# Kernel tuning notes

Hardware: AMD Instinct MI355X
Metric: run time of the kernel (lower is better)

Reference implementation:

```python
"""Hybrid decoder trunk: 2 pre-RMSNorm layers, each with a parallel-head-group token mixer
(dilated sliding-window ALiBi attention heads + short gated convolution channel groups,
sharing one combined input projection and one output projection), followed by a
gated MLP with a causal depthwise convolution between up-projection and activation.
A final RMSNorm closes the trunk.

Inputs:  x (BATCH, SEQ, D_MODEL) float32 plus per-layer parameters stacked on a leading DEPTH axis.
Output:  (BATCH, SEQ, D_MODEL).
"""
import jax, jax.numpy as jnp
from jax import lax

D_MODEL = 1024
BATCH = 16
SEQ = 2048
DEPTH = 2

D_MIX = D_MODEL
D_ATTN = D_MIX // 2
D_CONV = D_MIX - D_ATTN
HEAD_DIM = 64
N_HEADS = D_ATTN // HEAD_DIM
CONV_GROUP = 64
N_CONV_GROUPS = D_CONV // CONV_GROUP
DILATED_CONFIGS = ((128, 1), (512, 4), (2048, 16))
BAND_BLOCK = 128
CONV_WIDTH = 3
FFN_CONV_WIDTH = 3
D_FF = 2816
EPS = 1e-6


def rmsnorm(x, g):
    xf = x.astype(jnp.float32)
    y = xf * lax.rsqrt(jnp.mean(xf * xf, axis=-1, keepdims=True) + EPS)
    return (y * g.astype(jnp.float32)).astype(x.dtype)


def group_rmsnorm(x, g, n_groups):
    shp = x.shape
    xg = x.reshape(*shp[:-1], n_groups, shp[-1] // n_groups)
    return rmsnorm(xg, g.reshape(n_groups, -1)).reshape(shp)


def causal_dwconv(u, w):
    K = w.shape[0]
    S = u.shape[1]
    up = jnp.pad(u, ((0, 0), (K - 1, 0), (0, 0)))
    return sum(up[:, k:k + S] * w[k].astype(u.dtype) for k in range(K))


def alibi_slopes(n):
    return 2.0 ** (-8.0 * jnp.arange(1, n + 1, dtype=jnp.float32) / n)


def dilated_branch(q, k, v, slopes, window, dilation):
    """Causal dilated sliding window: query t attends to t, t-d, ..., t-window.
    q, k, v: [B, H, S, hd] float32 (q pre-scaled). Returns unnormalised output
    [B,H,S,hd], row max [B,H,S], softmax denominator [B,H,S]."""
    B, H, S, hd = q.shape
    span = window // dilation
    L = S // dilation
    nb = -(-L // BAND_BLOCK)
    Lp = nb * BAND_BLOCK

    def to_blocks(t):
        t = t.reshape(B, H, L, dilation, hd).transpose(0, 1, 3, 2, 4)
        t = jnp.pad(t, ((0, 0), (0, 0), (0, 0), (0, Lp - L), (0, 0)))
        return t.reshape(B, H, dilation, nb, BAND_BLOCK, hd)

    def with_prev(t):
        prev = jnp.pad(t, ((0, 0), (0, 0), (0, 0), (1, 0), (0, 0), (0, 0)))[:, :, :, :-1]
        return jnp.concatenate([prev, t], axis=-2)

    qb, kb, vb = to_blocks(q), to_blocks(k), to_blocks(v)
    kk, vv = with_prev(kb), with_prev(vb)
    s = jnp.einsum('bhrnqd,bhrnkd->bhrnqk', qb, kk)
    i = jnp.arange(BAND_BLOCK)[:, None]
    j = jnp.arange(2 * BAND_BLOCK)[None, :]
    dist = BAND_BLOCK + i - j
    blk = jnp.arange(nb)[:, None, None]
    valid = (dist >= 0) & (dist <= span) & ((blk > 0) | (j >= BAND_BLOCK))
    bias = -(slopes * dilation).reshape(1, H, 1, 1, 1, 1) * dist.astype(jnp.float32)
    s = jnp.where(valid, s + bias, -jnp.inf)
    m = jnp.max(s, axis=-1)
    p = jnp.exp(s - m[..., None])
    l = jnp.sum(p, axis=-1)
    o = jnp.einsum('bhrnqk,bhrnkd->bhrnqd', p, vv)

    def from_blocks(t):
        rest = t.shape[5:]
        t = t.reshape(B, H, dilation, Lp, *rest)[:, :, :, :L]
        t = jnp.moveaxis(t, 2, 3)
        return t.reshape(B, H, S, *rest)

    return from_blocks(o), from_blocks(m), from_blocks(l)


def dilated_attention(q, k, v):
    slopes = alibi_slopes(q.shape[1])
    outs = [dilated_branch(q, k, v, slopes, w, d) for (w, d) in DILATED_CONFIGS]
    m_max = jnp.max(jnp.stack([m for (_, m, _) in outs]), axis=0)
    num = sum(o * jnp.exp(m - m_max)[..., None] for (o, m, _) in outs)
    den = sum(l * jnp.exp(m - m_max) for (_, m, l) in outs)
    return num / den[..., None]


def hybrid_mixer(h, w_in, mix_conv_w, attn_out_g, conv_out_g, w_out):
    B, S, _ = h.shape
    proj = h @ w_in
    q, k, v, gate_b, gate_c, u = jnp.split(
        proj, [D_ATTN, 2 * D_ATTN, 3 * D_ATTN, 3 * D_ATTN + D_CONV, 3 * D_ATTN + 2 * D_CONV], axis=-1)

    def heads(t):
        return t.reshape(B, S, N_HEADS, HEAD_DIM).transpose(0, 2, 1, 3).astype(jnp.float32)

    attn = dilated_attention(heads(q) * (HEAD_DIM ** -0.5), heads(k), heads(v))
    attn = attn.transpose(0, 2, 1, 3).reshape(B, S, D_ATTN).astype(h.dtype)
    attn = group_rmsnorm(attn, attn_out_g, N_HEADS)

    y = gate_b * causal_dwconv(gate_c * u, mix_conv_w)
    y = group_rmsnorm(y, conv_out_g, N_CONV_GROUPS)

    return jnp.concatenate([attn, y], axis=-1) @ w_out


def conv_glu_ffn(h, ffn_up, ffn_conv_w, ffn_down):
    up = causal_dwconv(h @ ffn_up, ffn_conv_w)
    gate, val = jnp.split(up, 2, axis=-1)
    return (jax.nn.silu(gate) * val) @ ffn_down


def setup_inputs(seed: int = 0) -> dict:
    key = jax.random.key(seed)
    ks = jax.random.split(key, 12)
    f32 = jnp.float32
    n = jax.random.normal
    d_in = 3 * D_ATTN + 3 * D_CONV
    return {
        "x": n(ks[0], (BATCH, SEQ, D_MODEL), f32),
        "norm1_g": 1.0 + 0.02 * n(ks[1], (DEPTH, D_MODEL), f32),
        "w_in": n(ks[2], (DEPTH, D_MODEL, d_in), f32) * D_MODEL ** -0.5,
        "mix_conv_w": n(ks[3], (DEPTH, CONV_WIDTH, D_CONV), f32) * CONV_WIDTH ** -0.5,
        "attn_out_g": 1.0 + 0.02 * n(ks[4], (DEPTH, D_ATTN), f32),
        "conv_out_g": 1.0 + 0.02 * n(ks[5], (DEPTH, D_CONV), f32),
        "w_out": n(ks[6], (DEPTH, D_MIX, D_MODEL), f32) * D_MIX ** -0.5,
        "norm2_g": 1.0 + 0.02 * n(ks[7], (DEPTH, D_MODEL), f32),
        "ffn_up": n(ks[8], (DEPTH, D_MODEL, 2 * D_FF), f32) * D_MODEL ** -0.5,
        "ffn_conv_w": n(ks[9], (DEPTH, FFN_CONV_WIDTH, 2 * D_FF), f32) * FFN_CONV_WIDTH ** -0.5,
        "ffn_down": n(ks[10], (DEPTH, D_FF, D_MODEL), f32) * D_FF ** -0.5,
        "final_norm_g": 1.0 + 0.02 * n(ks[11], (D_MODEL,), f32),
    }


def reference(x, norm1_g, w_in, mix_conv_w, attn_out_g, conv_out_g, w_out,
              norm2_g, ffn_up, ffn_conv_w, ffn_down, final_norm_g):
    for layer in range(DEPTH):
        h = rmsnorm(x, norm1_g[layer])
        x = x + hybrid_mixer(h, w_in[layer], mix_conv_w[layer], attn_out_g[layer],
                             conv_out_g[layer], w_out[layer])
        h = rmsnorm(x, norm2_g[layer])
        x = x + conv_glu_ffn(h, ffn_up[layer], ffn_conv_w[layer], ffn_down[layer])
    return rmsnorm(x, final_norm_g)
```

## Files before the change

### kernel.hip

```cpp
#include <hip/hip_runtime.h>
#include <hip/hip_cooperative_groups.h>
#include <cstdio>
namespace cg = cooperative_groups;

#define LAS __attribute__((address_space(3)))
#define DI __device__ __forceinline__
typedef unsigned short bf16_t;
typedef short bf16x8 __attribute__((ext_vector_type(8)));
typedef short s16x4 __attribute__((ext_vector_type(4)));
typedef float f32x2 __attribute__((ext_vector_type(2)));
typedef float f32x4 __attribute__((ext_vector_type(4)));
typedef float f32x16 __attribute__((ext_vector_type(16)));
typedef unsigned u32x2 __attribute__((ext_vector_type(2)));
typedef unsigned u32x4 __attribute__((ext_vector_type(4)));
typedef __bf16 bf16v2 __attribute__((ext_vector_type(2)));

constexpr int T = 32768, SEQ = 2048, DM = 1024, DIN = 3072, DFF = 2816, DUP = 5632, NL = 2;
constexpr float EPS = 1e-6f;
constexpr int BM = 256, BK = 64, HALF = 128, HTB = HALF * BK * 2, STAGE_BYTES = 8 * HTB, NXCD = 8, WGM = 4;
constexpr int XCH_OFF = STAGE_BYTES, XB_ST_OFF = STAGE_BYTES + 2048, RST_OFF = STAGE_BYTES + 4096, LDS_BYTES = STAGE_BYTES + 4096 + 12 * 1024;
constexpr int NPHASE = 12;

constexpr size_t SZ_WIN = (size_t)DIN * DM * 2, SZ_WOUT = (size_t)DM * DM * 2, SZ_WUP = (size_t)DUP * DM * 2, SZ_WDN = (size_t)DM * DFF * 2;
constexpr size_t WS_WIN = 0, WS_WOUT = WS_WIN + NL * SZ_WIN, WS_WUP = WS_WOUT + NL * SZ_WOUT, WS_WDN = WS_WUP + NL * SZ_WUP;
// ... 93 lines not shown
            }
#pragma unroll
            for (int m = 0; m < 4; ++m) { const float q = xor16_32(sq[m]); if (fq == 0) ss[(size_t)(u.pn * 4 + wc) * T + row0 + ai * HALF + m * 16] = q; }
            asm volatile("" ::: "memory");
        }
    }
};

DI float dpp_shr1(float v) { return __int_as_float(__builtin_amdgcn_update_dpp(0, __float_as_int(v), 0x111, 0xf, 0xf, true)); }
DI float silu_mul(float g, float v) { return g * v * __builtin_amdgcn_rcpf(1.f + __builtin_amdgcn_exp2f(-1.44269504089f * g)); }

struct EpiUp {
    static constexpr bool PERM = true, ROWPERM = true;
    bf16_t* act; const float* ss; const float* cw; float* H;
    DI void operator()(f32x4 (&acc)[2][2][4][2], const Unit& u, int wr, int wc, int fr, int fq, LAS unsigned char* lds, int ui) const {
        const int row0 = u.pm * BM + wr * 128 + fr * 8;
        const int ct = wc * 32 + 8 * fq;
        {
            float s8[8];
#pragma unroll
            for (int i = 0; i < 8; ++i) s8[i] = 0.f;
#pragma unroll
            for (int pl = 0; pl < 4; ++pl) { const float* p = ss + (size_t)(4 * fq + pl) * T + row0; const f32x4 a = *(const f32x4*)p, b = *(const f32x4*)(p + 4);
#pragma unroll
                for (int i = 0; i < 4; ++i) { s8[i] += a[i]; s8[4 + i] += b[i]; } }
#pragma unroll
            for (int i = 0; i < 8; ++i) { const float rs = rsqrtf(xor16_32(s8[i]) * (1.f / DM) + EPS);
#pragma unroll
                for (int bj = 0; bj < 2; ++bj)
#pragma unroll
                    for (int n = 0; n < 2; ++n) acc[i >> 2][bj][i & 3][n] *= rs; }
        }
        LAS float* xch = (LAS float*)(lds + XCH_OFF);
        if (fr == 0 && wr == 0) {
#pragma unroll
            for (int k = 0; k < 2; ++k)
#pragma unroll
                for (int bj = 0; bj < 2; ++bj)
#pragma unroll
                    for (int n = 0; n < 2; ++n) *(f32x4*)(H + ((size_t)u.pm * 4 + k) * DUP + u.pn * BM + bj * HALF + ct + 4 * n) = acc[0][bj][k][n];
        }
        if (fr == 15) {
            if (wr == 1) {
#pragma unroll
                for (int k = 0; k < 2; ++k)
#pragma unroll
                    for (int bj = 0; bj < 2; ++bj)
#pragma unroll
                        for (int n = 0; n < 2; ++n) *(f32x4*)(H + ((size_t)u.pm * 4 + 2 + k) * DUP + u.pn * BM + bj * HALF + ct + 4 * n) = acc[1][bj][2 + k][n];
            } else {
#pragma unroll
                for (int k = 0; k < 2; ++k)
#pragma unroll
                    for (int bj = 0; bj < 2; ++bj)
#pragma unroll
                        for (int n = 0; n < 2; ++n) *(LAS f32x4*)(xch + ((wc * 4 + fq) * 2 + k) * 16 + (bj * 2 + n) * 4) = acc[1][bj][2 + k][n];
            }
        }
        asm volatile("s_waitcnt lgkmcnt(0)" ::: "memory");
        __builtin_amdgcn_s_barrier();
        asm volatile("" ::: "memory");
        const size_t cwc = (size_t)u.pn * 128 + ct;
#pragma unroll
        for (int n = 0; n < 2; ++n) {
            f32x4 w[2][3];
#pragma unroll
            for (int bj = 0; bj < 2; ++bj)
#pragma unroll
                for (int k = 0; k < 3; ++k) w[bj][k] = *(const f32x4*)(cw + (size_t)k * DUP + bj * DFF + cwc + 4 * n);
#pragma unroll
            for (int bj = 0; bj < 2; ++bj) {
                f32x4 h1, h2;
#pragma unroll
                for (int e = 0; e < 4; ++e) { h1[e] = dpp_shr1(acc[1][bj][3][n][e]); h2[e] = dpp_shr1(acc[1][bj][2][n][e]); }
                if (fr == 0) {
                    if (wr == 1) { h2 = *(LAS f32x4*)(xch + ((wc * 4 + fq) * 2 + 0) * 16 + (bj * 2 + n) * 4); h1 = *(LAS f32x4*)(xch + ((wc * 4 + fq) * 2 + 1) * 16 + (bj * 2 + n) * 4); }
                    else { h1 = (f32x4){0.f, 0.f, 0.f, 0.f}; h2 = h1; }
                }
#pragma unroll
                for (int i = 7; i >= 0; --i) {
                    const f32x4 p0 = acc[i >> 2][bj][i & 3][n];
                    const f32x4 p1 = (i >= 1) ? acc[(i - 1) >> 2][bj][(i - 1) & 3][n] : h1;
                    const f32x4 p2 = (i >= 2) ? acc[(i - 2) >> 2][bj][(i - 2) & 3][n] : (i == 1 ? h1 : h2);
                    acc[i >> 2][bj][i & 3][n] = w[bj][2] * p0 + w[bj][1] * p1 + w[bj][0] * p2;
                }
            }
#pragma unroll
            for (int i = 0; i < 8; ++i)
#pragma unroll
                for (int e = 0; e < 4; ++e) acc[i >> 2][0][i & 3][n][e] = silu_mul(acc[i >> 2][0][i & 3][n][e], acc[i >> 2][1][i & 3][n][e]);
            asm volatile("" ::: "memory");
        }
#pragma unroll
        for (int i = 0; i < 8; ++i) { const f32x4 v0 = acc[i >> 2][0][i & 3][0], v1 = acc[i >> 2][0][i & 3][1];
            u32x4 o; o.x = pk2(v0[0], v0[1]); o.y = pk2(v0[2], v0[3]); o.z = pk2(v1[0], v1[1]); o.w = pk2(v1[2], v1[3]);
            *(u32x4*)(act + (size_t)(row0 + i) * DFF + cwc) = o; asm volatile("" ::: "memory"); }
    }
};

DI void rstd_table(LAS unsigned char* lds, const StaticOrder& S, const float* __restrict__ ss, const int tid) {
    LAS float* rt = (LAS float*)(lds + RST_OFF);
    const int row = tid & 255, par = tid >> 8;
    Unit u;
    for (int i = par; S.next(i, u); i += 2) {
        const float* p = ss + (size_t)u.pm * BM + row; float s = 0.f;
#pragma unroll
        for (int pl = 0; pl < 16; ++pl) s += p[(size_t)pl * T];
        rt[i * 256 + row] = rsqrtf(s * (1.f / DM) + EPS);
    }
    __syncthreads();
}

template <class Epi>
DI void gemm_phase(LAS unsigned char* lds, const Gemm g, const StaticOrder& S, const Epi& E, const int tid) {
    const int wid = __builtin_amdgcn_readfirstlane(tid >> 6), lane = tid & 63, wr = wid >> 2, wc = wid & 3, fr = lane & 15, fq = lane >> 4;
    const int K = g.K, nt = K / BK;
    unsigned voffA[2], voffB[2];
#pragma unroll
    for (int i = 0; i < 2; ++i) { int R, C; stage_rc(tid * 16 + i * 8192, R, C); const int Rb = Epi::PERM ? ((R & ~31) + perm32(R & 31)) : R;
        voffB[i] = (unsigned)(Rb * K + C) * 2u;
        const int Ra = Epi::ROWPERM ? (128 * (R >> 6) + 8 * (R & 15) + ((R >> 4) & 3)) : R;
        voffA[i] = (unsigned)(Ra * K + C) * 2u; }
    const size_t kstep = (size_t)(BK * 2);
    const size_t hstep = (size_t)HALF * K * 2;
    const size_t tstep = 2 * hstep;
    const size_t astep = Epi::ROWPERM ? (size_t)4 * K * 2 : hstep;
    const unsigned ldsw = (unsigned)wid * 1024u;
    const int aoff = lds_byte(wr * 64 + fr, fq * 8), boff = lds_byte(wc * 32 + fr, fq * 8);
#define PG8_SA(b, h) (((b) * 2 + (h)) * HTB)
#define PG8_SB(b, h) ((4 + (b) * 2 + (h)) * HTB)
#define PG8_STAGE(bufoff, gbase, voff) do { _Pragma("unroll") for (int _i = 0; _i < 2; ++_i) \
        __builtin_amdgcn_global_load_lds((const unsigned*)((const char*)(gbase) + (voff)[_i]), (LAS unsigned*)(lds + (bufoff) + ldsw + _i * 8192), 16, 0, 0); } while (0)
#define PG8_LDA(dst, b, h) do { _Pragma("unroll") for (int m = 0; m < 4; ++m) _Pragma("unroll") for (int k = 0; k < 2; ++k) dst[m][k] = *(const LAS bf16x8*)(lds + PG8_SA(b, h) + aoff + m * 2048 + k * 1024); } while (0)
#define PG8_LDB(dst, b, h) do { _Pragma("unroll") for (int n = 0; n < 2; ++n) _Pragma("unroll") for (int k = 0; k < 2; ++k) dst[n][k] = *(const LAS bf16x8*)(lds + PG8_SB(b, h) + boff + n * 2048 + k * 1024); } while (0)
#define PG8_MMA(ai, bj, At, Bt) do { __builtin_amdgcn_s_setprio(1); _Pragma("unroll") for (int m = 0; m < 4; ++m) _Pragma("unroll") for (int n = 0; n < 2; ++n) _Pragma("unroll") for (int k = 0; k < 2; ++k) \
        acc[ai][bj][m][n] = __builtin_amdgcn_mfma_f32_16x16x32_bf16(Bt[n][k], At[m][k], acc[ai][bj][m][n], 0, 0, 0); __builtin_amdgcn_s_setprio(0); } while (0)
#define PG8_WAIT_V(n) asm volatile("s_waitcnt vmcnt(" #n ")" ::: "memory")
#define PG8_WAIT_L(n) asm volatile("s_waitcnt lgkmcnt(" #n ")" ::: "memory")
#define PG8_BAR __builtin_amdgcn_s_barrier()
#define PG8_SCHED __builtin_amdgcn_sched_barrier(0)
    Unit cur, nxt; int ui = 0;
    if (!S.next(0, cur)) return;
    f32x4 acc[2][2][4][2];
#pragma unroll
    for (int a = 0; a < 2; ++a)
#pragma unroll
        for (int b = 0; b < 2; ++b)
#pragma unroll
            for (int m = 0; m < 4; ++m)
#pragma unroll
                for (int n = 0; n < 2; ++n) acc[a][b][m][n] = (f32x4){0.f, 0.f, 0.f, 0.f};
    bf16x8 At[4][2], B0[2][2], B1[2][2];
    const char* cA = (const char*)g.A + (size_t)cur.pm * tstep; const char* cB = (const char*)g.Bt + (size_t)cur.pn * tstep;
    PG8_STAGE(PG8_SB(0, 0), cB, voffB); PG8_STAGE(PG8_SA(0, 0), cA, voffA); PG8_STAGE(PG8_SB(0, 1), cB + hstep, voffB); PG8_STAGE(PG8_SA(0, 1), cA + astep, voffA);
    if (wr == 1) PG8_BAR;
    PG8_WAIT_V(4); PG8_BAR;
    PG8_STAGE(PG8_SB(1, 0), cB + kstep, voffB); PG8_STAGE(PG8_SA(1, 0), cA + kstep, voffA); PG8_STAGE(PG8_SB(1, 1), cB + hstep + kstep, voffB);
    PG8_WAIT_V(6); PG8_BAR;
    for (;;) {
        const bool has_next = S.next(ui + 1, nxt);
        const char* nA = has_next ? (const char*)g.A + (size_t)nxt.pm * tstep : cA; const char* nB = has_next ? (const char*)g.Bt + (size_t)nxt.pn * tstep : cB;
        for (int t = 0; t < nt; t += 2) {
            const bool last = (t == nt - 2);
            const char* a1 = cA + (size_t)(t + 1) * kstep;
            const char* a2 = last ? nA : cA + (size_t)(t + 2) * kstep; const char* b2 = last ? nB : cB + (size_t)(t + 2) * kstep;
            const char* a3 = a2 + kstep; const char* b3 = b2 + kstep;
            PG8_LDB(B0, 0, 0); PG8_SCHED; PG8_LDA(At, 0, 0); PG8_STAGE(PG8_SA(1, 1), a1 + astep, voffA);
            PG8_WAIT_L(8); PG8_BAR; PG8_WAIT_L(0); PG8_MMA(0, 0, At, B0); PG8_BAR; PG8_SCHED;
            PG8_LDB(B1, 0, 1); PG8_STAGE(PG8_SB(0, 0), b2, voffB);
            PG8_BAR; PG8_WAIT_L(0); PG8_MMA(0, 1, At, B1); PG8_BAR;
            PG8_LDA(At, 0, 1); PG8_STAGE(PG8_SA(0, 0), a2, voffA);
            PG8_BAR; PG8_WAIT_L(0); PG8_MMA(1, 0, At, B0); PG8_BAR; PG8_SCHED;
            PG8_STAGE(PG8_SB(0, 1), b2 + hstep, voffB);
            PG8_WAIT_V(6); PG8_BAR; PG8_MMA(1, 1, At, B1); PG8_BAR;
            PG8_LDB(B0, 1, 0); PG8_SCHED; PG8_LDA(At, 1, 0); PG8_STAGE(PG8_SA(0, 1), a2 + astep, voffA);
            PG8_WAIT_L(8); PG8_BAR; PG8_WAIT_L(0); PG8_MMA(0, 0, At, B0); PG8_BAR; PG8_SCHED;
            PG8_LDB(B1, 1, 1); PG8_STAGE(PG8_SB(1, 0), b3, voffB);
            PG8_BAR; PG8_WAIT_L(0); PG8_MMA(0, 1, At, B1); PG8_BAR;
            PG8_LDA(At, 1, 1); PG8_STAGE(PG8_SA(1, 0), a3, voffA);
            PG8_BAR; PG8_WAIT_L(0); PG8_MMA(1, 0, At, B0); PG8_BAR; PG8_SCHED;
            PG8_STAGE(PG8_SB(1, 1), b3 + hstep, voffB);
            PG8_WAIT_V(6); PG8_BAR; PG8_MMA(1, 1, At, B1); PG8_BAR;
        }
        { int fr2 = fr, fq2 = fq; asm volatile("" : "+v"(fr2), "+v"(fq2));
          E(acc, cur, wr, wc, fr2, fq2, lds, ui); }
        if (!has_next) break;
#pragma unroll
        for (int a = 0; a < 2; ++a)
#pragma unroll
            for (int b = 0; b < 2; ++b)
#pragma unroll
                for (int m = 0; m < 4; ++m)
#pragma unroll
                    for (int n = 0; n < 2; ++n) acc[a][b][m][n] = (f32x4){0.f, 0.f, 0.f, 0.f};
        cur = nxt; cA = nA; cB = nB; ++ui;
    }
    PG8_WAIT_V(0);
    if (wr == 0) PG8_BAR;
    PG8_BAR;
#undef PG8_SA
#undef PG8_SB
#undef PG8_STAGE
#undef PG8_LDA
#undef PG8_LDB
#undef PG8_MMA
#undef PG8_WAIT_V
#undef PG8_WAIT_L
#undef PG8_BAR
#undef PG8_SCHED
}

struct WItem { const float* W; const float* g; bf16_t* WT; int K, N, k0, n0, drow0; };
DI void transpose_load(const WItem& w, float (&v)[32], int lane) {
    const float* rb = w.W + (size_t)w.k0 * w.N + w.n0;
    const unsigned lo = (unsigned)(lane >> 5) * (unsigned)w.N + (unsigned)(lane & 31), hl = (unsigned)(lane >> 5);
    const float* gb = w.g ? w.g + w.k0 : nullptr;
#pragma unroll
    for (int i = 0; i < 32; ++i) { const float gv = gb ? gb[hl + 2u * i] : 1.f;
        v[i] = rb[lo + (unsigned)(2 * i) * (unsigned)w.N] * gv; }
}
DI void transpose_finish(const WItem& w, const float (&v)[32], LAS float* scr, int lane) {
#pragma unroll
    for (int i = 0; i < 32; ++i) scr[(2 * i + (lane >> 5)) * 33 + (lane & 31)] = v[i];
    asm volatile("s_waitcnt lgkmcnt(0)" ::: "memory");
    const int c = lane & 7;
#pragma unroll
    for (int j = 0; j < 4; ++j) { const int n = (lane >> 3) + 8 * j; const LAS float* sp = scr + (8 * c) * 33 + n;
        u32x4 o; o.x = pk2(sp[0], sp[33]); o.y = pk2(sp[2 * 33], sp[3 * 33]); o.z = pk2(sp[4 * 33], sp[5 * 33]); o.w = pk2(sp[6 * 33], sp[7 * 33]);
        *(u32x4*)(w.WT + (size_t)(w.drow0 + n) * w.K + w.k0 + 8 * c) = o; }
    asm volatile("s_waitcnt lgkmcnt(0)" ::: "memory");
}

constexpr int I_IN = 16 * 96, I_OUT = 16 * 32, I_UP = 16 * 176, I_DN = 44 * 32, I_L = I_IN + I_OUT + I_UP + I_DN;
DI WItem weight_desc(PP p, int it) {
    WItem w; const int l = it / I_L; int r = it % I_L;
    if (r < I_IN) { const int kb = r / 96, nb = r % 96;
        w.W = p->w_in + (size_t)l * DM * DIN; w.g = p->norm1_g + l * DM; w.K = DM; w.N = DIN; w.WT = (bf16_t*)(p->ws + WS_WIN + l * SZ_WIN); w.k0 = kb * 64; w.n0 = nb * 32; w.drow0 = nb * 32; return w; }
    r -= I_IN;
    if (r < I_OUT) { const int kb = r / 32, nb = r % 32;
        w.W = p->w_out + (size_t)l * DM * DM; w.g = nullptr; w.K = DM; w.N = DM; w.WT = (bf16_t*)(p->ws + WS_WOUT + l * SZ_WOUT); w.k0 = kb * 64; w.n0 = nb * 32; w.drow0 = nb * 32; return w; }
    r -= I_OUT;
    if (r < I_UP) { const int kb = r / 176, nb = r % 176; const int n0 = nb * 32;
        const int drow = (n0 < DFF) ? ((n0 / 128) * 256 + (n0 % 128)) : (((n0 - DFF) / 128) * 256 + 128 + ((n0 - DFF) % 128));
        w.W = p->ffn_up + (size_t)l * DM * DUP; w.g = p->norm2_g + l * DM; w.K = DM; w.N = DUP; w.WT = (bf16_t*)(p->ws + WS_WUP + l * SZ_WUP); w.k0 = kb * 64; w.n0 = n0; w.drow0 = drow; return w; }
    r -= I_UP;
    { const int kb = r / 32, nb = r % 32;
        w.W = p->ffn_down + (size_t)l * DFF * DM; w.g = nullptr; w.K = DFF; w.N = DM; w.WT = (bf16_t*)(p->ws + WS_WDN + l * SZ_WDN); w.k0 = kb * 64; w.n0 = nb * 32; w.drow0 = nb * 32; return w; }
}
DI void weight_item(PP p, int it, LAS float* scr, int lane) { const WItem w = weight_desc(p, it); float v[32]; transpose_load(w, v, lane); transpose_finish(w, v, scr, lane); }
DI void weight_item2(PP p, int it0, int it1, bool has1, LAS float* scr, int lane) {
    const WItem w0 = weight_desc(p, it0), w1 = weight_desc(p, has1 ? it1 : it0);
    float v0[32], v1[32];
    transpose_load(w0, v0, lane); transpose_load(w1, v1, lane);
    transpose_finish(w0, v0, scr, lane);
    if (has1) transpose_finish(w1, v1, scr, lane);
}

DI void phase_prep(PP p, LAS unsigned char* lds, const int tid) {
    const int lane = tid & 63, wave = __builtin_amdgcn_readfirstlane(tid >> 6);
    const int gw = blockIdx.x * 8 + wave, NGW = gridDim.x * 8;
    {
        bf16_t* xb = (bf16_t*)(p->ws + WS_XB); float* ss = (float*)(p->ws + WS_SS); const float* x = p->x;
        for (int row0 = gw * 4; row0 < T; row0 += NGW * 4) {
            f32x4 xa[4][2], xc[4][2];
#pragma unroll
            for (int q = 0; q < 4; ++q)
#pragma unroll
                for (int j = 0; j < 2; ++j) { const size_t o = (size_t)(row0 + q) * DM + 8 * lane + 512 * j; xa[q][j] = *(const f32x4*)(x + o); xc[q][j] = *(const f32x4*)(x + o + 4); }
#pragma unroll
            for (int q = 0; q < 4; ++q) {
                float sq = 0.f;
#pragma unroll
                for (int j = 0; j < 2; ++j) { const size_t o = (size_t)(row0 + q) * DM + 8 * lane + 512 * j; const f32x4 a = xa[q][j], b = xc[q][j];
                    u32x4 w; w.x = pk2(a[0], a[1]); w.y = pk2(a[2], a[3]); w.z = pk2(b[0], b[1]); w.w = pk2(b[2], b[3]);
                    *(u32x4*)(xb + o) = w;
                    sq += (bf_lo(w.x) * bf_lo(w.x) + bf_hi(w.x) * bf_hi(w.x)) + (bf_lo(w.y) * bf_lo(w.y) + bf_hi(w.y) * bf_hi(w.y))
                        + (bf_lo(w.z) * bf_lo(w.z) + bf_hi(w.z) * bf_hi(w.z)) + (bf_lo(w.w) * bf_lo(w.w) + bf_hi(w.w) * bf_hi(w.w)); }
#pragma unroll
                for (int o = 1; o < 64; o <<= 1) sq += __shfl_xor(sq, o);
                if (lane < 16) ss[(size_t)lane * T + row0 + q] = (lane == 0) ? sq : 0.f;
            }
        }
    }
    LAS float* scr = (LAS float*)(lds + wave * 8448);
    for (int it = gw; it < I_IN; it += NGW) weight_item(p, it, scr, lane);
}

struct KV { u32x4 k[4]; u32x4 v[4]; };
constexpr int NT = 23;
DI bool tile_desc(int tt, int p0, int& kbase, int& kstride, int& W, int& cls) {
    if (tt < 8) { kstride = 1; kbase = p0 - 128 + 32 * tt; W = 128; cls = -1; }
    else if (tt < 11) { kstride = 4; kbase = p0 - 512 + 128 * (tt - 8); W = 512; cls = 0; }
    else { kstride = 4; kbase = p0 - 640 - 128 * (tt - 11); W = 2048; cls = 1; }
    return kbase + kstride * 31 >= 0;
}
DI int next_tile(int tt, int p0) { int kb, ks, W, cls; for (++tt; tt < NT; ++tt) if (tile_desc(tt, p0, kb, ks, W, cls)) break; return tt; }
DI void load_kv_at(KV& t, const bf16_t* __restrict__ base, int h, int kbase, int kstride, int vrow0, int vch) {
#pragma unroll
    for (int i = 0; i < 4; ++i) { int vpos = kbase + kstride * (vrow0 + 8 * i); vpos = vpos < 0 ? 0 : vpos;
        const bf16_t* rp = base + (size_t)vpos * DIN + h * 64 + 8 * vch;
        t.k[i] = *(const u32x4*)(rp + 512); t.v[i] = *(const u32x4*)(rp + 1024); }
}
DI void load_kv(KV& t, const bf16_t* __restrict__ base, int h, int tt, int p0, const bf16_t* __restrict__ nbase, int nh, int np0, int vrow0, int vch) {
    const bool here = tt < NT;
    int kbase, kstride, W, cls; tile_desc(here ? tt : next_tile(-1, np0), here ? p0 : np0, kbase, kstride, W, cls);
    load_kv_at(t, here ? base : nbase, here ? h : nh, kbase, kstride, vrow0, vch);
}

struct AttnState { float mrun, lrun; f32x16 o0, o1; };

DI void attn_tile(AttnState& st, const KV& t, const bf16x8 (&qf)[4], int tt, int p0, int qpos, int r, int hh, int vrow0, int vch, LAS unsigned char* vptr, unsigned ta0, unsigned ta1, float slope2, float sc) {
    int kbase, kstride, W, cls; tile_desc(tt, p0, kbase, kstride, W, cls);
#pragma unroll
    for (int i = 0; i < 4; ++i) { const int vr = vrow0 + 8 * i;
        *(LAS u32x4*)(vptr + 4096 + vr * 128 + ((vch ^ (vr & 7)) << 4)) = t.k[i];
        *(LAS u32x4*)(vptr + vr * 128 + ((vch * 16) ^ (((vr >> 1) & 1) << 6))) = t.v[i]; }
    bf16x8 kf[4];
#pragma unroll
    for (int c = 0; c < 4; ++c) kf[c] = *(const LAS bf16x8*)(vptr + 4096 + r * 128 + (((2 * c + hh) ^ (r & 7)) << 4));
    f32x16 S;
#pragma unroll
    for (int i = 0; i < 16; ++i) S[i] = 0.f;
#pragma unroll
    for (int c = 0; c < 4; ++c) S = __builtin_amdgcn_mfma_f32_32x32x16_bf16(kf[c], qf[c], S, 0, 0, 0);
#define SC_(x) asm("" : "+v"(x))
    const float dist0 = (float)(qpos - kbase - kstride * 4 * hh), nks = -(float)kstride, nsl = -slope2;
    float sv[16];
    float tmax = -3.0e38f;
    if (cls < 0) {
        const float half = 0.5f * (float)(qpos < W ? qpos : W), dpb = dist0 - half, K0 = -slope2 * half;
        const float hq = 0.5f * (float)qpos;
        const int e3 = (r - hh) & 3; const bool pe0 = e3 == 0, pe2 = e3 == 2;
#pragma unroll
        for (int i = 0; i < 16; ++i) { const float cf = (float)((i & 3) + 8 * (i >> 2));
            float dp = __builtin_fmaf(nks, cf, dpb);
            SC_(dp);
            float sx = __builtin_fmaf(S[i], sc, __builtin_fmaf(dp, nsl, K0));
            const bool v1 = __builtin_fabsf(dp) <= half;
            if ((i & 3) == 0) {
                const bool v4 = __builtin_fabsf(dp + (half - hq)) <= hq;
                const bool v16 = (((i >> 2) & 1) ? pe2 : pe0) && v4;
                const float add = v1 ? (v16 ? 1.5849625f : 1.f) : (v16 ? 1.f : 0.f);
                sx = v4 ? sx + add : -3.0e38f;
            } else sx = v1 ? sx : -3.0e38f;
            SC_(sx);
            sv[i] = sx; tmax = fmaxf(tmax, sx); }
    } else {
        const float hA = (cls == 0) ? 0.5f * (float)(qpos < 512 ? qpos : 512) : -1.f;
        const float hB = 0.5f * (float)qpos;
        const int rc = r & 3;
#pragma unroll
        for (int i = 0; i < 16; ++i) { const float cf = (float)((i & 3) + 8 * (i >> 2));
            float dist = __builtin_fmaf(nks, cf, dist0);
            SC_(dist);
            const bool vA = __builtin_fabsf(dist - hA) <= hA;
            const bool vB = (rc == (i & 3)) && (__builtin_fabsf(dist - hB) <= hB);
            float sx = __builtin_fmaf(S[i], sc, dist * nsl);
            sx += (vA && vB) ? 1.f : 0.f;
            sx = (vA || vB) ? sx : -3.0e38f;
            SC_(sx);
            sv[i] = sx; tmax = fmaxf(tmax, sx); }
    }
    s16x4 t0, t1, t2, t3, t4, t5, t6, t7;
    asm volatile("s_waitcnt lgkmcnt(0)\n\t"
                 "ds_read_b64_tr_b16 %0, %8\n\tds_read_b64_tr_b16 %1, %8 offset:1024\n\tds_read_b64_tr_b16 %2, %8 offset:2048\n\tds_read_b64_tr_b16 %3, %8 offset:3072\n\t"
                 "ds_read_b64_tr_b16 %4, %9\n\tds_read_b64_tr_b16 %5, %9 offset:1024\n\tds_read_b64_tr_b16 %6, %9 offset:2048\n\tds_read_b64_tr_b16 %7, %9 offset:3072"
                 : "=&v"(t0), "=&v"(t1), "=&v"(t2), "=&v"(t3), "=&v"(t4), "=&v"(t5), "=&v"(t6), "=&v"(t7) : "v"(ta0), "v"(ta1) : "memory");
    if (__builtin_amdgcn_ballot_w64(tmax > st.mrun + 8.f) != 0ull) {
        tmax = fmaxf(tmax, __shfl_xor(tmax, 32));
        const float mnew = fmaxf(st.mrun, tmax), alpha = __builtin_amdgcn_exp2f(st.mrun - mnew); st.mrun = mnew;
        st.lrun *= alpha;
#pragma unroll
        for (int i = 0; i < 16; ++i) { float a0 = st.o0[i] * alpha, a1 = st.o1[i] * alpha; SC_(a0); SC_(a1); st.o0[i] = a0; st.o1[i] = a1; }
    }
    const float mn = st.mrun;
    float psum = 0.f;
#pragma unroll
    for (int i = 0; i < 16; ++i) { float e = sv[i] - mn; SC_(e); float pv = __builtin_amdgcn_exp2f(e); SC_(pv); S[i] = pv; psum += pv; }
    st.lrun += psum;
#undef SC_
    bf16x8 pf[2];
#pragma unroll
    for (int s = 0; s < 2; ++s) { u32x4 w; w.x = pk2(S[8 * s], S[8 * s + 1]); w.y = pk2(S[8 * s + 2], S[8 * s + 3]); w.z = pk2(S[8 * s + 4], S[8 * s + 5]); w.w = pk2(S[8 * s + 6], S[8 * s + 7]);
        pf[s] = __builtin_bit_cast(bf16x8, w); }
    asm volatile("s_waitcnt lgkmcnt(0)" : "+v"(t0), "+v"(t1), "+v"(t2), "+v"(t3), "+v"(t4), "+v"(t5), "+v"(t6), "+v"(t7) :: "memory");
    const bf16x8 v00 = __builtin_shufflevector(t0, t1, 0, 1, 2, 3, 4, 5, 6, 7), v01 = __builtin_shufflevector(t2, t3, 0, 1, 2, 3, 4, 5, 6, 7);
    const bf16x8 v10 = __builtin_shufflevector(t4, t5, 0, 1, 2, 3, 4, 5, 6, 7), v11 = __builtin_shufflevector(t6, t7, 0, 1, 2, 3, 4, 5, 6, 7);
    st.o0 = __builtin_amdgcn_mfma_f32_32x32x16_bf16(v00, pf[0], st.o0, 0, 0, 0);
    st.o0 = __builtin_amdgcn_mfma_f32_32x32x16_bf16(v01, pf[1], st.o0, 0, 0, 0);
    st.o1 = __builtin_amdgcn_mfma_f32_32x32x16_bf16(v10, pf[0], st.o1, 0, 0, 0);
    st.o1 = __builtin_amdgcn_mfma_f32_32x32x16_bf16(v11, pf[1], st.o1, 0, 0, 0);
}

DI void attn_item(const bf16_t* __restrict__ proj, bf16_t* __restrict__ mixed, const LAS float* ogl, unsigned vlds, LAS unsigned char* vptr, int b, int h, int p0,
                  int nb, int nh, int np0, KV& ta, bf16x8 (&qf)[4], int lane) {
    const int r = lane & 31, hh = lane >> 5;
    const bf16_t* base = proj + (size_t)b * SEQ * DIN; const bf16_t* nbase = proj + (size_t)nb * SEQ * DIN;
    const int qpos = p0 + 4 * r;
    AttnState st; st.mrun = -1e30f; st.lrun = 0.f;
#pragma unroll
    for (int i = 0; i < 16; ++i) { st.o0[i] = 0.f; st.o1[i] = 0.f; }
    const float slope2 = __builtin_amdgcn_exp2f(-(float)(h + 1)) * 1.44269504089f;
    const float sc = 0.125f * 1.44269504089f;
    const int i16 = lane & 15, tq = i16 >> 2, tp = i16 & 3, gsub = (lane >> 4) & 1;
    const unsigned ta0 = vlds + (unsigned)((4 * hh + tq) * 128 + ((32 * gsub + 8 * tp) ^ (64 * ((tq >> 1) & 1))));
    const unsigned ta1 = ta0 ^ 64u;
    const int vrow0 = lane >> 3, vch = lane & 7;
    KV tb;
    int cur = next_tile(-1, p0);
    bool in_tb;
    for (;;) {
        int nxt = next_tile(cur, p0);
        load_kv(tb, base, h, nxt, p0, nbase, nh, np0, vrow0, vch);
        attn_tile(st, ta, qf, cur, p0, qpos, r, hh, vrow0, vch, vptr, ta0, ta1, slope2, sc);
        if (nxt >= NT) { in_tb = true; break; }
        cur = nxt; nxt = next_tile(cur, p0);
        load_kv(ta, base, h, nxt, p0, nbase, nh, np0, vrow0, vch);
        attn_tile(st, tb, qf, cur, p0, qpos, r, hh, vrow0, vch, vptr, ta0, ta1, slope2, sc);
        if (nxt >= NT) { in_tb = false; break; }
        cur = nxt;
    }
    { const int nq = np0 + 4 * r;
#pragma unroll
      for (int c = 0; c < 4; ++c) qf[c] = *(const bf16x8*)(nbase + (size_t)nq * DIN + nh * 64 + 16 * c + 8 * hh); }
    float lrun = st.lrun + __shfl_xor(st.lrun, 32);
    const float inv = 1.f / lrun;
    float ssq = 0.f;
#pragma unroll
    for (int i = 0; i < 16; ++i) { st.o0[i] *= inv; st.o1[i] *= inv; ssq += st.o0[i] * st.o0[i] + st.o1[i] * st.o1[i]; }
    ssq += __shfl_xor(ssq, 32);
    const float rstd = rsqrtf(ssq * (1.f / 64.f) + EPS);
    bf16_t* orow = mixed + ((size_t)b * SEQ + qpos) * DM + h * 64;
#pragma unroll
    for (int gi = 0; gi < 4; ++gi) { const int d0 = 8 * gi + 4 * hh;
        const f32x4 g0 = *(const LAS f32x4*)(ogl + h * 64 + d0), g1 = *(const LAS f32x4*)(ogl + h * 64 + 32 + d0);
        u32x2 w0, w1;
        w0.x = pk2(st.o0[4 * gi] * rstd * g0[0], st.o0[4 * gi + 1] * rstd * g0[1]); w0.y = pk2(st.o0[4 * gi + 2] * rstd * g0[2], st.o0[4 * gi + 3] * rstd * g0[3]);
        w1.x = pk2(st.o1[4 * gi] * rstd * g1[0], st.o1[4 * gi + 1] * rstd * g1[1]); w1.y = pk2(st.o1[4 * gi + 2] * rstd * g1[2], st.o1[4 * gi + 3] * rstd * g1[3]);
        *(u32x2*)(orow + d0) = w0; *(u32x2*)(orow + 32 + d0) = w1; }
    if (in_tb) ta = tb;
}

DI void unpack8(const u32x4 v, float (&f)[8]) { f[0] = bf_lo(v.x); f[1] = bf_hi(v.x); f[2] = bf_lo(v.y); f[3] = bf_hi(v.y); f[4] = bf_lo(v.z); f[5] = bf_hi(v.z); f[6] = bf_lo(v.w); f[7] = bf_hi(v.w); }

DI void phase_mixer(PP p, int layer, LAS unsigned char* lds, const int tid) {
    const int lane = tid & 63, wave = __builtin_amdgcn_readfirstlane(tid >> 6);
    const bf16_t* proj = (const bf16_t*)(p->ws + WS_PROJ); bf16_t* mixed = (bf16_t*)(p->ws + WS_MIX);
    const int G = gridDim.x, bid = blockIdx.x;
    const int vB = (G % 8 == 0) ? ((bid % 8) * (G / 8) + bid / 8) : bid;
    {
        const float* cw = p->mix_conv_w + (size_t)layer * 3 * 512; const float* cg_ = p->conv_out_g + (size_t)layer * 512;
        const int ch0 = 8 * lane; const int NW = G * 8, gw = vB * 8 + wave; const int per = T / NW;
        float w0[8], w1[8], w2[8], gg[8];
#pragma unroll
        for (int i = 0; i < 8; ++i) { w0[i] = cw[ch0 + i]; w1[i] = cw[512 + ch0 + i]; w2[i] = cw[1024 + ch0 + i]; gg[i] = cg_[ch0 + i]; }
        const int t0 = gw * per;
        float p1[8], p2[8];
#pragma unroll
        for (int i = 0; i < 8; ++i) { p1[i] = 0.f; p2[i] = 0.f; }
        if ((t0 % SEQ) != 0) {
            float a[8], c[8];
            unpack8(*(const u32x4*)(proj + (size_t)(t0 - 2) * DIN + 2048 + ch0), a); unpack8(*(const u32x4*)(proj + (size_t)(t0 - 2) * DIN + 2560 + ch0), c);
#pragma unroll
            for (int i = 0; i < 8; ++i) p2[i] = a[i] * c[i];
            unpack8(*(const u32x4*)(proj + (size_t)(t0 - 1) * DIN + 2048 + ch0), a); unpack8(*(const u32x4*)(proj + (size_t)(t0 - 1) * DIN + 2560 + ch0), c);
#pragma unroll
            for (int i = 0; i < 8; ++i) p1[i] = a[i] * c[i];
        }
        for (int t = t0; t < t0 + per; t += 4) {
            u32x4 rb[4], ra[4], rc[4];
#pragma unroll
            for (int q = 0; q < 4; ++q) { const bf16_t* pr = proj + (size_t)(t + q) * DIN + ch0; rb[q] = *(const u32x4*)(pr + 1536); ra[q] = *(const u32x4*)(pr + 2048); rc[q] = *(const u32x4*)(pr + 2560); }
#pragma unroll
            for (int q = 0; q < 4; ++q) {
                float gb[8], a[8], c[8], y[8];
                unpack8(rb[q], gb); unpack8(ra[q], a); unpack8(rc[q], c);
                float sq = 0.f;
#pragma unroll
                for (int i = 0; i < 8; ++i) { const float cu = a[i] * c[i]; y[i] = gb[i] * (w0[i] * p2[i] + w1[i] * p1[i] + w2[i] * cu); p2[i] = p1[i]; p1[i] = cu; sq += y[i] * y[i]; }
                sq += __shfl_xor(sq, 1); sq += __shfl_xor(sq, 2); sq += __shfl_xor(sq, 4);
                const float rs = rsqrtf(sq * (1.f / 64.f) + EPS);
                u32x4 o; o.x = pk2(y[0] * rs * gg[0], y[1] * rs * gg[1]); o.y = pk2(y[2] * rs * gg[2], y[3] * rs * gg[3]); o.z = pk2(y[4] * rs * gg[4], y[5] * rs * gg[5]); o.w = pk2(y[6] * rs * gg[6], y[7] * rs * gg[7]);
                *(u32x4*)(mixed + (size_t)(t + q) * DM + 512 + ch0) = o;
            }
        }
    }
    {
        const float* og = p->attn_out_g + (size_t)layer * 512;
        LAS float* ogl = (LAS float*)(lds + RST_OFF);
        ogl[tid] = og[tid]; __syncthreads();
        LAS unsigned char* vptr = lds + wave * 8192; const unsigned vlds = (unsigned)(size_t)vptr;
        if (G == 256) {
            const int xcd = vB / 32, wl = (vB % 32) * 8 + wave;
            LAS float* scr = (LAS float*)(lds + 65536 + wave * 8448); const int gw = bid * 8 + wave; int wit = I_IN + gw;
            KV ta; bf16x8 qf[4];
            { const int bh = xcd * 16 + wl / 64, c = wl % 64, p0 = 128 * (c >> 2) + (c & 3);
              const bf16_t* base = proj + (size_t)(bh >> 3) * SEQ * DIN; const int r = lane & 31, hh = lane >> 5;
#pragma unroll
              for (int cc = 0; cc < 4; ++cc) qf[cc] = *(const bf16x8*)(base + (size_t)(p0 + 4 * r) * DIN + (bh & 7) * 64 + 16 * cc + 8 * hh);
              int kb, ks, W, cls; tile_desc(next_tile(-1, p0), p0, kb, ks, W, cls); load_kv_at(ta, base, bh & 7, kb, ks, lane >> 3, lane & 7); }
            for (int k = 0; k < 4; ++k) {
                const int bh = xcd * 16 + k * 4 + wl / 64, c = (wl % 64 + 16 * k) % 64;
                const int kn = k < 3 ? k + 1 : k, nbh = xcd * 16 + kn * 4 + wl / 64, nc = (wl % 64 + 16 * kn) % 64;
                attn_item(proj, mixed, ogl, vlds, vptr, bh >> 3, bh & 7, 128 * (c >> 2) + (c & 3), nbh >> 3, nbh & 7, 128 * (nc >> 2) + (nc & 3), ta, qf, lane);
                if (layer == 0 && wit < NL * I_L) { weight_item2(p, wit, wit + G * 8, wit + G * 8 < NL * I_L, scr, lane); wit += 2 * G * 8; }
            }
        }
    }
}

DI void fixup_tile(PP p, int layer, const int tid, const int pm) {
    if ((pm & 7) == 0) return;
    const float* H = (const float*)(p->ws + WS_H); bf16_t* act = (bf16_t*)(p->ws + WS_PROJ); const float* cw = p->ffn_conv_w + (size_t)layer * 3 * DUP;
    const float* Hc = H + (size_t)pm * 4 * DUP; const float* Hp = H + (size_t)(pm - 1) * 4 * DUP;
    for (int idx = tid; idx < 2 * DFF; idx += 512) {
        const int i = idx / DFF, c = idx % DFF;
        const int gcol = (c >> 7) * 256 + (c & 127), vcol = gcol + 128;
        float g0, g1, g2, v0, v1, v2;
        if (i == 0) { g0 = Hc[gcol]; g1 = Hp[3 * DUP + gcol]; g2 = Hp[2 * DUP + gcol]; v0 = Hc[vcol]; v1 = Hp[3 * DUP + vcol]; v2 = Hp[2 * DUP + vcol]; }
        else { g0 = Hc[DUP + gcol]; g1 = Hc[gcol]; g2 = Hp[3 * DUP + gcol]; v0 = Hc[DUP + vcol]; v1 = Hc[vcol]; v2 = Hp[3 * DUP + vcol]; }
        const float yg = cw[2 * DUP + c] * g0 + cw[DUP + c] * g1 + cw[c] * g2;
        const float yv = cw[2 * DUP + DFF + c] * v0 + cw[DUP + DFF + c] * v1 + cw[DFF + c] * v2;
        const float a = silu_mul(yg, yv);
        const unsigned pk = pk2(a, a);
        act[(size_t)(pm * 256 + i) * DFF + c] = (bf16_t)(pk & 0xffffu);
    }
}

DI void phase_final(PP p, const int tid) {
    const int lane = tid & 63, wave = tid >> 6; const float* ss = (const float*)(p->ws + WS_SS); const bf16_t* xb = (const bf16_t*)(p->ws + WS_XB);
    f32x4 g[4];
#pragma unroll
    for (int j = 0; j < 2; ++j) { g[2 * j] = *(const f32x4*)(p->final_norm_g + 8 * lane + 512 * j); g[2 * j + 1] = *(const f32x4*)(p->final_norm_g + 8 * lane + 512 * j + 4); }
    for (int row0 = (blockIdx.x * 8 + wave) * 4; row0 < T; row0 += gridDim.x * 8 * 4) {
        u32x4 xv[4][2]; float sr[4];
#pragma unroll
        for (int q = 0; q < 4; ++q) {
#pragma unroll
            for (int j = 0; j < 2; ++j) xv[q][j] = *(const u32x4*)(xb + (size_t)(row0 + q) * DM + 8 * lane + 512 * j);
            float s = 0.f;
#pragma unroll
            for (int pl = 0; pl < 16; ++pl) s += ss[(size_t)pl * T + row0 + q];
            sr[q] = rsqrtf(s * (1.f / DM) + EPS);
        }
#pragma unroll
        for (int q = 0; q < 4; ++q)
#pragma unroll
            for (int j = 0; j < 2; ++j) { const size_t o = (size_t)(row0 + q) * DM + 8 * lane + 512 * j; const u32x4 x4 = xv[q][j]; const float rs = sr[q];
                f32x4 v0 = {bf_lo(x4.x), bf_hi(x4.x), bf_lo(x4.y), bf_hi(x4.y)}, v1 = {bf_lo(x4.z), bf_hi(x4.z), bf_lo(x4.w), bf_hi(x4.w)};
                *(f32x4*)(p->out + o) = v0 * rs * g[2 * j]; *(f32x4*)(p->out + o + 4) = v1 * rs * g[2 * j + 1]; }
    }
}

#define XB_TMO      128
#define XB_XCNT(j)  (256  + 64 * (j))
#define XB_XSUB(j)  (1280 + 64 * (j))
#define XB_XGEN(j)  (2304 + 64 * (j))
#define XB_TOP      3328
#define XB_TOPGEN   3392
#define XCD_BAR_WORDS 3456
#define XB_SPIN_CAP (1u << 18)
DI unsigned xb_ld(unsigned* p)              { return __hip_atomic_load(p, __ATOMIC_RELAXED, __HIP_MEMORY_SCOPE_AGENT); }
DI unsigned xb_add(unsigned* p, unsigned v) { return __hip_atomic_fetch_add(p, v, __ATOMIC_RELAXED, __HIP_MEMORY_SCOPE_AGENT); }
DI unsigned xb_xcc_id() { return (unsigned)__builtin_amdgcn_s_getreg((3 << 11) | 20) & 0xFu; }
#define XB_SPIN(cond, bar) do { unsigned _sp = 0; while (cond) { __builtin_amdgcn_s_sleep(1); \
    if ((++_sp & 255u) == 0u) { if (xb_ld(&(bar)[XB_TMO])) break; if (_sp > XB_SPIN_CAP) { atomicAdd(&(bar)[XB_TMO], 1u); break; } } } } while (0)
struct XcdBarrier { unsigned* bar; unsigned x; volatile LAS unsigned* st; };
DI XcdBarrier xcd_barrier_post(unsigned* bar, volatile LAS unsigned* st) {
    XcdBarrier b; b.bar = bar; b.x = xb_xcc_id(); b.st = st;
    if (threadIdx.x == 0) (void)xb_add(&bar[XB_XCNT(b.x)], 1u);
    return b;
}
DI void xcd_barrier_complete(unsigned* bar, unsigned x, unsigned& nloc, unsigned& nx) {
    const unsigned G = gridDim.x * gridDim.y * gridDim.z;
    unsigned sum, cnt, mine, sp = 0u;
    for (;;) {
        sum = 0u; cnt = 0u; mine = 0u;
#pragma unroll
        for (unsigned j = 0; j < 16; ++j) { const unsigned c = xb_ld(&bar[XB_XCNT(j)]); sum += c; cnt += (c > 0u) ? 1u : 0u; mine = (j == x) ? c : mine; }
        if (sum == G) break;
        __builtin_amdgcn_s_sleep(1);
        if ((++sp & 255u) == 0u) { if (xb_ld(&bar[XB_TMO])) break; if (sp > XB_SPIN_CAP) { atomicAdd(&bar[XB_TMO], 1u); break; } }
    }
    nloc = mine > 0u ? mine : 1u; nx = cnt > 0u ? cnt : 1u;
}
DI void xcd_barrier(const XcdBarrier& b, const int tid) {
    asm volatile("s_waitcnt vmcnt(0)" ::: "memory");
    __syncthreads();
    if (tid == 0) {
        unsigned* bar = b.bar; asm volatile("" : "+s"(bar));
        __builtin_amdgcn_s_waitcnt(0);
        unsigned nloc = b.st[0], nx = b.st[1];
        if (nloc == 0u) { xcd_barrier_complete(bar, b.x, nloc, nx); b.st[0] = nloc; b.st[1] = nx; }
        const unsigned old = xb_add(&bar[XB_XSUB(b.x)], 1u);
        const unsigned gen = old / nloc;
        if (old + 1u == (gen + 1u) * nloc) {
            __builtin_amdgcn_fence(__ATOMIC_RELEASE, "agent");
            asm volatile("s_waitcnt vmcnt(0)" ::: "memory");
            const unsigned og = xb_add(&bar[XB_TOP], 1u);
            const unsigned tg = og / nx;
            if (og + 1u == (tg + 1u) * nx) xb_add(&bar[XB_TOPGEN], 1u);
            else XB_SPIN(xb_ld(&bar[XB_TOPGEN]) == tg, bar);
            __builtin_amdgcn_fence(__ATOMIC_ACQUIRE, "agent");
            xb_add(&bar[XB_XGEN(b.x)], 1u);
            asm volatile("s_waitcnt vmcnt(0)" ::: "memory");
        } else {
            XB_SPIN(xb_ld(&bar[XB_XGEN(b.x)]) == gen, bar);
            __builtin_amdgcn_fence(__ATOMIC_ACQUIRE, "agent");
            asm volatile("s_waitcnt vmcnt(0)" ::: "memory");
        }
    }
    __syncthreads();
}

__global__ __launch_bounds__(512, 2) void fwd_kernel(Params parg) {
    extern __shared__ __attribute__((aligned(16))) unsigned char shm[];
    LAS unsigned char* lds = (LAS unsigned char*)shm;
    const int ph_lo = parg.ph_lo, ph_hi = parg.ph_hi, coop = parg.coop;
    const int wave_id = __builtin_amdgcn_readfirstlane((int)(threadIdx.x >> 6));
    volatile LAS unsigned* xst = (volatile LAS unsigned*)(lds + XB_ST_OFF);
    if (threadIdx.x == 0) { xst[0] = 0u; xst[1] = 0u; xst[2] = 0u; xst[3] = 0u; }
    __syncthreads();
    XcdBarrier xb_; xb_.bar = (unsigned*)(parg.ws + WS_BAR); xb_.x = 0; xb_.st = xst;
    if (coop == 1) xb_ = xcd_barrier_post((unsigned*)(parg.ws + WS_BAR), xst);
#ifdef PROBE_REP
    for (int ph2 = ph_lo; ph2 < ph_hi + 1; ++ph2) {
        const int ph = ph2 <= PROBE_REP ? ph2 : ph2 - 1;
#else
    for (int ph = ph_lo; ph < ph_hi; ++ph) {
#endif
        int wv_ = wave_id; asm volatile("" : "+s"(wv_));
        int tid = wv_ * 64 + (int)__builtin_amdgcn_mbcnt_hi(~0u, __builtin_amdgcn_mbcnt_lo(~0u, 0u)); asm volatile("" : "+v"(tid));
        PP p = (PP)__builtin_amdgcn_kernarg_segment_ptr(); asm volatile("" : "+s"(p));
        unsigned char* ws = p->ws;
        bf16_t* xb = (bf16_t*)(ws + WS_XB); float* ss = (float*)(ws + WS_SS);
        StaticOrder S;
        if (ph == 0) phase_prep(p, lds, tid);
        else if (ph == NPHASE - 1) phase_final(p, tid);
        else {
            const int layer = (ph - 1) / 5, sub = (ph - 1) % 5;
            if (sub == 0) {
                Gemm g; g.A = xb; g.Bt = (const bf16_t*)(ws + WS_WIN + layer * SZ_WIN); g.M = T; g.N = DIN; g.K = DM;
                EpiProj E; E.O = (bf16_t*)(ws + WS_PROJ); E.ss = ss;
                S.init(g.M, g.N, (int)gridDim.x, (int)blockIdx.x);
                rstd_table(lds, S, ss, tid);
                gemm_phase<EpiProj>(lds, g, S, E, tid);
            } else if (sub == 1) {
                phase_mixer(p, layer, lds, tid);
            } else if (sub == 2 || sub == 4) {
                Gemm g; g.M = T; g.N = DM;
                if (sub == 2) { g.A = (const bf16_t*)(ws + WS_MIX); g.Bt = (const bf16_t*)(ws + WS_WOUT + layer * SZ_WOUT); g.K = DM; }
                else { g.A = (const bf16_t*)(ws + WS_PROJ); g.Bt = (const bf16_t*)(ws + WS_WDN + layer * SZ_WDN); g.K = DFF; }
                EpiRes E; E.xb = xb; E.ss = ss;
                S.init(g.M, g.N, (int)gridDim.x, (int)blockIdx.x);
                if (sub == 4) {
                    Unit u; for (int i = 0; S.next(i, u); ++i) fixup_tile(p, layer, tid, u.pm);
                    asm volatile("s_waitcnt vmcnt(0)" ::: "memory"); __syncthreads();
// ... 47 lines not shown
```

Before: 2.003 ms.

## Coarsen GEMM pipeline phases and read attention out-gain from global memory

```diff
diff --git a/kernel.hip b/kernel.hip
--- a/kernel.hip
+++ b/kernel.hip
@@ -269,9 +269,9 @@
                 for (int n = 0; n < 2; ++n) acc[a][b][m][n] = (f32x4){0.f, 0.f, 0.f, 0.f};
     bf16x8 At[4][2], B0[2][2], B1[2][2];
     const char* cA = (const char*)g.A + (size_t)cur.pm * tstep; const char* cB = (const char*)g.Bt + (size_t)cur.pn * tstep;
-    PG8_STAGE(PG8_SB(0, 0), cB, voffB); PG8_STAGE(PG8_SA(0, 0), cA, voffA); PG8_STAGE(PG8_SB(0, 1), cB + hstep, voffB); PG8_STAGE(PG8_SA(0, 1), cA + astep, voffA);
+    PG8_STAGE(PG8_SB(0, 0), cB, voffB); PG8_STAGE(PG8_SB(0, 1), cB + hstep, voffB); PG8_STAGE(PG8_SA(0, 0), cA, voffA); PG8_STAGE(PG8_SA(0, 1), cA + astep, voffA);
     if (wr == 1) PG8_BAR;
-    PG8_WAIT_V(4); PG8_BAR;
+    PG8_WAIT_V(2); PG8_BAR;
     PG8_STAGE(PG8_SB(1, 0), cB + kstep, voffB); PG8_STAGE(PG8_SA(1, 0), cA + kstep, voffA); PG8_STAGE(PG8_SB(1, 1), cB + hstep + kstep, voffB);
     PG8_WAIT_V(6); PG8_BAR;
     for (;;) {
@@ -282,22 +282,14 @@
             const char* a1 = cA + (size_t)(t + 1) * kstep;
             const char* a2 = last ? nA : cA + (size_t)(t + 2) * kstep; const char* b2 = last ? nB : cB + (size_t)(t + 2) * kstep;
             const char* a3 = a2 + kstep; const char* b3 = b2 + kstep;
-            PG8_LDB(B0, 0, 0); PG8_SCHED; PG8_LDA(At, 0, 0); PG8_STAGE(PG8_SA(1, 1), a1 + astep, voffA);
-            PG8_WAIT_L(8); PG8_BAR; PG8_WAIT_L(0); PG8_MMA(0, 0, At, B0); PG8_BAR; PG8_SCHED;
-            PG8_LDB(B1, 0, 1); PG8_STAGE(PG8_SB(0, 0), b2, voffB);
-            PG8_BAR; PG8_WAIT_L(0); PG8_MMA(0, 1, At, B1); PG8_BAR;
-            PG8_LDA(At, 0, 1); PG8_STAGE(PG8_SA(0, 0), a2, voffA);
-            PG8_BAR; PG8_WAIT_L(0); PG8_MMA(1, 0, At, B0); PG8_BAR; PG8_SCHED;
-            PG8_STAGE(PG8_SB(0, 1), b2 + hstep, voffB);
-            PG8_WAIT_V(6); PG8_BAR; PG8_MMA(1, 1, At, B1); PG8_BAR;
-            PG8_LDB(B0, 1, 0); PG8_SCHED; PG8_LDA(At, 1, 0); PG8_STAGE(PG8_SA(0, 1), a2 + astep, voffA);
-            PG8_WAIT_L(8); PG8_BAR; PG8_WAIT_L(0); PG8_MMA(0, 0, At, B0); PG8_BAR; PG8_SCHED;
-            PG8_LDB(B1, 1, 1); PG8_STAGE(PG8_SB(1, 0), b3, voffB);
-            PG8_BAR; PG8_WAIT_L(0); PG8_MMA(0, 1, At, B1); PG8_BAR;
-            PG8_LDA(At, 1, 1); PG8_STAGE(PG8_SA(1, 0), a3, voffA);
-            PG8_BAR; PG8_WAIT_L(0); PG8_MMA(1, 0, At, B0); PG8_BAR; PG8_SCHED;
-            PG8_STAGE(PG8_SB(1, 1), b3 + hstep, voffB);
-            PG8_WAIT_V(6); PG8_BAR; PG8_MMA(1, 1, At, B1); PG8_BAR;
+            PG8_LDB(B0, 0, 0); PG8_LDB(B1, 0, 1); PG8_SCHED; PG8_LDA(At, 0, 0); PG8_STAGE(PG8_SA(1, 1), a1 + astep, voffA);
+            PG8_WAIT_V(8); PG8_WAIT_L(0); PG8_BAR; PG8_MMA(0, 0, At, B0); PG8_MMA(0, 1, At, B1); PG8_BAR; PG8_SCHED;
+            PG8_LDA(At, 0, 1); PG8_STAGE(PG8_SB(0, 0), b2, voffB); PG8_STAGE(PG8_SB(0, 1), b2 + hstep, voffB); PG8_STAGE(PG8_SA(0, 0), a2, voffA);
+            PG8_WAIT_V(8); PG8_WAIT_L(0); PG8_BAR; PG8_MMA(1, 0, At, B0); PG8_MMA(1, 1, At, B1); PG8_BAR; PG8_SCHED;
+            PG8_LDB(B0, 1, 0); PG8_LDB(B1, 1, 1); PG8_SCHED; PG8_LDA(At, 1, 0); PG8_STAGE(PG8_SA(0, 1), a2 + astep, voffA);
+            PG8_WAIT_V(8); PG8_WAIT_L(0); PG8_BAR; PG8_MMA(0, 0, At, B0); PG8_MMA(0, 1, At, B1); PG8_BAR; PG8_SCHED;
+            PG8_LDA(At, 1, 1); PG8_STAGE(PG8_SB(1, 0), b3, voffB); PG8_STAGE(PG8_SB(1, 1), b3 + hstep, voffB); PG8_STAGE(PG8_SA(1, 0), a3, voffA);
+            PG8_WAIT_V(8); PG8_WAIT_L(0); PG8_BAR; PG8_MMA(1, 0, At, B0); PG8_MMA(1, 1, At, B1); PG8_BAR; PG8_SCHED;
         }
         { int fr2 = fr, fq2 = fq; asm volatile("" : "+v"(fr2), "+v"(fq2));
           E(acc, cur, wr, wc, fr2, fq2, lds, ui); }
@@ -509,7 +501,7 @@
     st.o1 = __builtin_amdgcn_mfma_f32_32x32x16_bf16(v11, pf[1], st.o1, 0, 0, 0);
 }
 
-DI void attn_item(const bf16_t* __restrict__ proj, bf16_t* __restrict__ mixed, const LAS float* ogl, unsigned vlds, LAS unsigned char* vptr, int b, int h, int p0,
+DI void attn_item(const bf16_t* __restrict__ proj, bf16_t* __restrict__ mixed, const float* __restrict__ og, unsigned vlds, LAS unsigned char* vptr, int b, int h, int p0,
                   int nb, int nh, int np0, KV& ta, bf16x8 (&qf)[4], int lane) {
     const int r = lane & 31, hh = lane >> 5;
     const bf16_t* base = proj + (size_t)b * SEQ * DIN; const bf16_t* nbase = proj + (size_t)nb * SEQ * DIN;
@@ -550,7 +542,7 @@
     bf16_t* orow = mixed + ((size_t)b * SEQ + qpos) * DM + h * 64;
 #pragma unroll
     for (int gi = 0; gi < 4; ++gi) { const int d0 = 8 * gi + 4 * hh;
-        const f32x4 g0 = *(const LAS f32x4*)(ogl + h * 64 + d0), g1 = *(const LAS f32x4*)(ogl + h * 64 + 32 + d0);
+        const f32x4 g0 = *(const f32x4*)(og + h * 64 + d0), g1 = *(const f32x4*)(og + h * 64 + 32 + d0);
         u32x2 w0, w1;
         w0.x = pk2(st.o0[4 * gi] * rstd * g0[0], st.o0[4 * gi + 1] * rstd * g0[1]); w0.y = pk2(st.o0[4 * gi + 2] * rstd * g0[2], st.o0[4 * gi + 3] * rstd * g0[3]);
         w1.x = pk2(st.o1[4 * gi] * rstd * g1[0], st.o1[4 * gi + 1] * rstd * g1[1]); w1.y = pk2(st.o1[4 * gi + 2] * rstd * g1[2], st.o1[4 * gi + 3] * rstd * g1[3]);
@@ -604,8 +596,6 @@
     }
     {
         const float* og = p->attn_out_g + (size_t)layer * 512;
-        LAS float* ogl = (LAS float*)(lds + RST_OFF);
-        ogl[tid] = og[tid]; __syncthreads();
         LAS unsigned char* vptr = lds + wave * 8192; const unsigned vlds = (unsigned)(size_t)vptr;
         if (G == 256) {
             const int xcd = vB / 32, wl = (vB % 32) * 8 + wave;
@@ -619,7 +609,7 @@
             for (int k = 0; k < 4; ++k) {
                 const int bh = xcd * 16 + k * 4 + wl / 64, c = (wl % 64 + 16 * k) % 64;
                 const int kn = k < 3 ? k + 1 : k, nbh = xcd * 16 + kn * 4 + wl / 64, nc = (wl % 64 + 16 * kn) % 64;
-                attn_item(proj, mixed, ogl, vlds, vptr, bh >> 3, bh & 7, 128 * (c >> 2) + (c & 3), nbh >> 3, nbh & 7, 128 * (nc >> 2) + (nc & 3), ta, qf, lane);
+                attn_item(proj, mixed, og, vlds, vptr, bh >> 3, bh & 7, 128 * (c >> 2) + (c & 3), nbh >> 3, nbh & 7, 128 * (nc >> 2) + (nc & 3), ta, qf, lane);
                 if (layer == 0 && wit < NL * I_L) { weight_item2(p, wit, wit + G * 8, wit + G * 8 < NL * I_L, scr, lane); wit += 2 * G * 8; }
             }
         }
```

Result: no change. 1.969 ms (-1.7%).
